# Performance work log

Hardware: AMD Instinct MI355X
Metric: run time of the kernel (lower is better)

## Reference

```python
"""Hybrid parallel-head-group backbone for a flow-matching generator over latent tokens.

Inputs:
  x     (BATCH, SEQ, D_MODEL)      noisy latent tokens on a flattened GRID_W-wide grid
  c     (BATCH, D_MODEL)           per-sample conditioning vector (timestep + pooled condition)
  ctx   (BATCH, CTX_LEN, D_MODEL)  context token sequence (un-noised prefix, no grid, no position)
  c_ctx (D_MODEL,)                 learned constant conditioning vector for context tokens
  per-layer weights stacked on a leading DEPTH axis.
Output:
  latent stream (BATCH, SEQ, D_MODEL) after DEPTH layers.

Each layer: adaLN-modulated input -> ONE combined input projection whose columns are
partitioned among three head groups (differential attention | short gated conv | 2-D Fourier)
-> concatenation -> ONE output projection -> gated DeepNorm post-LN residual; then a
squared-ReLU MLP with the same gated DeepNorm post-LN residual. Context tokens run through
the same weights (modulated by c_ctx) and read only context; latent tokens attend to all
context keys plus all latent keys in one softmax.
"""
import math
import jax, jax.numpy as jnp
from jax import lax

D_MODEL = 1024
BATCH = 2
SEQ = 16384
DEPTH = 4

GRID_W = 64
CTX_LEN = 256

N_ATT_HEADS = 4
ATT_HEAD_DIM = 64
ATT_V_DIM = 2 * ATT_HEAD_DIM
QK_WIDTH = N_ATT_HEADS * 2 * ATT_HEAD_DIM
ATT_WIDTH = N_ATT_HEADS * ATT_V_DIM
CONV_WIDTH = D_MODEL // 4
CONV_WIDTH_K = 3
FOURIER_WIDTH = D_MODEL // 4
FOURIER_GROUPS = 4
FOURIER_GROUP_DIM = FOURIER_WIDTH // FOURIER_GROUPS

MIX_WIDTH = ATT_WIDTH + CONV_WIDTH + FOURIER_WIDTH
IN_WIDTH = 2 * QK_WIDTH + ATT_WIDTH + 3 * CONV_WIDTH + FOURIER_WIDTH
SPLITS = (QK_WIDTH, 2 * QK_WIDTH, 2 * QK_WIDTH + ATT_WIDTH,
          2 * QK_WIDTH + ATT_WIDTH + CONV_WIDTH,
          2 * QK_WIDTH + ATT_WIDTH + 2 * CONV_WIDTH,
          2 * QK_WIDTH + ATT_WIDTH + 3 * CONV_WIDTH)

D_FF = 4 * D_MODEL
Q_BLOCK = 128
ROPE_BASE = 10000.0
LN_EPS = 1e-5
RMS_EPS = 1e-5
DEEPNORM_ALPHA = (2 * DEPTH) ** 0.25
DEEPNORM_BETA = (8 * DEPTH) ** -0.25


def layer_norm(x, g, b):
    xf = x.astype(jnp.float32)
    mu = jnp.mean(xf, axis=-1, keepdims=True)
    var = jnp.mean(jnp.square(xf - mu), axis=-1, keepdims=True)
    y = (xf - mu) * lax.rsqrt(var + LN_EPS)
    return (y * g.astype(jnp.float32) + b.astype(jnp.float32)).astype(x.dtype)


def rms_norm(x, w):
    xf = x.astype(jnp.float32)
    y = xf * lax.rsqrt(jnp.mean(jnp.square(xf), axis=-1, keepdims=True) + RMS_EPS)
    return (y * w.astype(jnp.float32)).astype(x.dtype)


def modulate(x, shift, scale):
    return x * (1.0 + scale) + shift


def axial_rope(x, rows, cols):
    half = ATT_HEAD_DIM // 2
    quarter = half // 2
    inv_freq = 1.0 / (ROPE_BASE ** (jnp.arange(0, half, 2, dtype=jnp.float32) / half))

    def rot(xa, pos):
        ang = pos.astype(jnp.float32)[:, None] * inv_freq[None, :]
        cos = jnp.cos(ang)[None, :, None, None, :].astype(xa.dtype)
        sin = jnp.sin(ang)[None, :, None, None, :].astype(xa.dtype)
        x1, x2 = xa[..., :quarter], xa[..., quarter:]
        return jnp.concatenate([x1 * cos - x2 * sin, x2 * cos + x1 * sin], axis=-1)

    return jnp.concatenate([rot(x[..., :half], rows), rot(x[..., half:], cols)], axis=-1)


def split_proj(p):
    B, L, _ = p.shape
    q, k, v, u, gb, gc, f = jnp.split(p, SPLITS, axis=-1)
    q = q.reshape(B, L, N_ATT_HEADS, 2, ATT_HEAD_DIM)
    k = k.reshape(B, L, N_ATT_HEADS, 2, ATT_HEAD_DIM)
    v = v.reshape(B, L, N_ATT_HEADS, ATT_V_DIM)
    return q, k, v, u, gb, gc, f


def diff_attention(q, k, v, lam):
    s = jnp.einsum('bqhpd,bkhpd->bhpqk', q, k).astype(jnp.float32) * (ATT_HEAD_DIM ** -0.5)
    p = jax.nn.softmax(s, axis=-1)
    a = p[:, :, 0] - lam * p[:, :, 1]
    return jnp.einsum('bhqk,bkhe->bqhe', a.astype(v.dtype), v)


def diff_attention_blocked(q, k, v, lam):
    B, L = q.shape[0], q.shape[1]
    nb = L // Q_BLOCK
    qb = q.reshape(B, nb, Q_BLOCK, N_ATT_HEADS, 2, ATT_HEAD_DIM).transpose(1, 0, 2, 3, 4, 5)
    out = lax.map(lambda qi: diff_attention(qi, k, v, lam), qb)
    return out.transpose(1, 0, 2, 3, 4).reshape(B, L, N_ATT_HEADS, ATT_V_DIM)


def diff_head_out(o, subln_w, lam_init):
    B, L = o.shape[0], o.shape[1]
    return (rms_norm(o, subln_w) * (1.0 - lam_init)).reshape(B, L, ATT_WIDTH)


def short_conv(u, gb, gc, w, b):
    z = gc * u
    y = lax.conv_general_dilated(z, w[:, None, :].astype(z.dtype), window_strides=(1,),
                                 padding=((1, 1),), dimension_numbers=('NWC', 'WIO', 'NWC'),
                                 feature_group_count=CONV_WIDTH)
    return gb * (y + b)


def fourier_mix(f):
    B, L, _ = f.shape
    fg = f.reshape(B, L, FOURIER_GROUPS, FOURIER_GROUP_DIM).astype(jnp.float32)
    F = jnp.fft.fftn(fg, axes=(1, 3), norm='ortho')
    return jnp.real(F).reshape(B, L, FOURIER_WIDTH).astype(f.dtype)


def squared_relu_mlp(h, w_up, w_down):
    return jnp.square(jax.nn.relu(h @ w_up)) @ w_down


def setup_inputs(seed: int = 0) -> dict:
    key = jax.random.key(seed)
    ks = jax.random.split(key, 20)
    f32 = jnp.float32
    D = D_MODEL
    x = jax.random.normal(ks[0], (BATCH, SEQ, D), f32)
    c = jax.random.normal(ks[1], (BATCH, D), f32)
    ctx = jax.random.normal(ks[2], (BATCH, CTX_LEN, D), f32)
    c_ctx = jax.random.normal(ks[3], (D,), f32)
    w_mod = jax.random.normal(ks[4], (DEPTH, D, 6 * D), f32) * D ** -0.5
    b_mod = jax.random.normal(ks[5], (DEPTH, 6 * D), f32) * 0.02
    col_scale = jnp.ones((IN_WIDTH,), f32).at[2 * QK_WIDTH:2 * QK_WIDTH + ATT_WIDTH].set(DEEPNORM_BETA)
    w_in = jax.random.normal(ks[6], (DEPTH, D, IN_WIDTH), f32) * D ** -0.5 * col_scale
    diff_lambda = jax.random.normal(ks[7], (DEPTH, 4, ATT_HEAD_DIM), f32) * 0.1
    subln_w = 1.0 + 0.02 * jax.random.normal(ks[8], (DEPTH, ATT_V_DIM), f32)
    conv_w = jax.random.normal(ks[9], (DEPTH, CONV_WIDTH_K, CONV_WIDTH), f32) * CONV_WIDTH_K ** -0.5
    conv_b = jax.random.normal(ks[10], (DEPTH, CONV_WIDTH), f32) * 0.02
    w_out = jax.random.normal(ks[11], (DEPTH, MIX_WIDTH, D), f32) * MIX_WIDTH ** -0.5 * DEEPNORM_BETA
    ln1_g = 1.0 + 0.02 * jax.random.normal(ks[12], (DEPTH, D), f32)
    ln1_b = 0.02 * jax.random.normal(ks[13], (DEPTH, D), f32)
    w_up = jax.random.normal(ks[14], (DEPTH, D, D_FF), f32) * D ** -0.5 * DEEPNORM_BETA
    w_down = jax.random.normal(ks[15], (DEPTH, D_FF, D), f32) * D_FF ** -0.5 * DEEPNORM_BETA
    ln2_g = 1.0 + 0.02 * jax.random.normal(ks[16], (DEPTH, D), f32)
    ln2_b = 0.02 * jax.random.normal(ks[17], (DEPTH, D), f32)
    return {"x": x, "c": c, "ctx": ctx, "c_ctx": c_ctx, "w_mod": w_mod, "b_mod": b_mod,
            "w_in": w_in, "diff_lambda": diff_lambda, "subln_w": subln_w, "conv_w": conv_w,
            "conv_b": conv_b, "w_out": w_out, "ln1_g": ln1_g, "ln1_b": ln1_b, "w_up": w_up,
            "w_down": w_down, "ln2_g": ln2_g, "ln2_b": ln2_b}


def reference(x, c, ctx, c_ctx, w_mod, b_mod, w_in, diff_lambda, subln_w, conv_w, conv_b,
              w_out, ln1_g, ln1_b, w_up, w_down, ln2_g, ln2_b):
    B, S, D = x.shape
    ROWS = S // GRID_W
    rows = jnp.repeat(jnp.arange(ROWS), GRID_W)
    cols = jnp.tile(jnp.arange(GRID_W), ROWS)
    silu_c = jax.nn.silu(c)
    silu_cc = jax.nn.silu(c_ctx)

    for l in range(DEPTH):
        last = l == DEPTH - 1
        mod_x = (silu_c @ w_mod[l] + b_mod[l])[:, None, :]
        mod_c = (silu_cc @ w_mod[l] + b_mod[l])[None, None, :]
        sh1, sc1, g1, sh2, sc2, g2 = jnp.split(mod_x, 6, axis=-1)
        csh1, csc1, cg1, csh2, csc2, cg2 = jnp.split(mod_c, 6, axis=-1)

        lam_init = 0.8 - 0.6 * math.exp(-0.3 * l)
        lam_p = diff_lambda[l].astype(jnp.float32)
        lam = (jnp.exp(jnp.sum(lam_p[0] * lam_p[1])) - jnp.exp(jnp.sum(lam_p[2] * lam_p[3]))
               + lam_init)

        px = modulate(x, sh1, sc1) @ w_in[l]
        pc = modulate(ctx, csh1, csc1) @ w_in[l]
        qx, kx, vx, ux, gbx, gcx, fx = split_proj(px)
        qc, kc, vc, uc, gbc, gcc, fc = split_proj(pc)
        qx = axial_rope(qx, rows, cols)
        kx = axial_rope(kx, rows, cols)
        k_all = jnp.concatenate([kc, kx], axis=1)
        v_all = jnp.concatenate([vc, vx], axis=1)

        ox = diff_attention_blocked(qx, k_all, v_all, lam)
        mix_x = jnp.concatenate([
            diff_head_out(ox, subln_w[l], lam_init),
            short_conv(ux, gbx, gcx, conv_w[l], conv_b[l]),
            fourier_mix(fx)], axis=-1) @ w_out[l]
        x = layer_norm(DEEPNORM_ALPHA * x + g1 * mix_x, ln1_g[l], ln1_b[l])

        x = layer_norm(DEEPNORM_ALPHA * x + g2 * squared_relu_mlp(modulate(x, sh2, sc2), w_up[l], w_down[l]),
                       ln2_g[l], ln2_b[l])

        if not last:
            oc = diff_attention(qc, kc, vc, lam)
            mix_c = jnp.concatenate([
                diff_head_out(oc, subln_w[l], lam_init),
                short_conv(uc, gbc, gcc, conv_w[l], conv_b[l]),
                fourier_mix(fc)], axis=-1) @ w_out[l]
            ctx = layer_norm(DEEPNORM_ALPHA * ctx + cg1 * mix_c, ln1_g[l], ln1_b[l])
            ctx = layer_norm(DEEPNORM_ALPHA * ctx + cg2 * squared_relu_mlp(modulate(ctx, csh2, csc2), w_up[l], w_down[l]),
                             ln2_g[l], ln2_b[l])
    return x
```

## Files before the change

### kernel.hip

```cpp
#include <hip/hip_runtime.h>
#include <hip/hip_cooperative_groups.h>
#include <cstdio>
#include <cstdint>
namespace cg = cooperative_groups;

constexpr int DM = 1024, NBATCH = 2, SEQ = 16384, DEPTH = 4, CTXL = 256;
constexpr int RPB = CTXL + SEQ;
constexpr int MROWS = NBATCH * RPB;
constexpr int NIN = 2560, DFF = 4096;
constexpr int C_Q = 0, C_K = 512, C_V = 1024, C_U = 1536, C_GB = 1792, C_GC = 2048, C_F = 2304;
constexpr float LN_EPS = 1e-5f, RMS_EPS = 1e-5f;
constexpr float DN_ALPHA = 1.681792830507429f;

constexpr size_t WS_WIN = 0;
constexpr size_t WS_WOUT = WS_WIN + (size_t)DEPTH * NIN * DM * 2;
constexpr size_t WS_WUP = WS_WOUT + (size_t)DEPTH * DM * DM * 2;
constexpr size_t WS_WDN = WS_WUP + (size_t)DEPTH * DFF * DM * 2;
constexpr size_t WS_SMALL = WS_WDN + (size_t)DEPTH * DM * DFF * 2;
constexpr size_t SM_MOD = 0;
constexpr size_t SM_ROPEC = SM_MOD + (size_t)DEPTH * 3 * 6144 * 4;
constexpr size_t SM_ROPES = SM_ROPEC + 256 * 16 * 4;
constexpr size_t SM_W0T = SM_ROPES + 256 * 16 * 4;
constexpr size_t SM_W1 = SM_W0T + 128 * 64 * 2;
constexpr size_t SM_W2 = SM_W1 + 256 * 256 * 2;
// ... 178 lines not shown
typedef unsigned u32x2 __attribute__((ext_vector_type(2)));
using pg8::cvt_pk_bf16;
__device__ __forceinline__ bf16_t f2bf(float f) { return (bf16_t)(cvt_pk_bf16(f, f) & 0xffffu); }
__device__ __forceinline__ float bf2f(unsigned v) { return __uint_as_float(v << 16); }
__device__ __forceinline__ float bflo(unsigned w) { return __uint_as_float(w << 16); }
__device__ __forceinline__ float bfhi(unsigned w) { return __uint_as_float(w & 0xffff0000u); }
__device__ __forceinline__ float wave_sum(float v) {
#pragma unroll
    for (int o = 1; o < 64; o <<= 1) v += __shfl_xor(v, o);
    return v;
}
__device__ __forceinline__ int crow(int r, int hi) { return (r & 3) + 8 * (r >> 2) + 4 * hi; }
__device__ __forceinline__ float* xrow2(float* out, unsigned char* ws, int m) {
    const int b = m / RPB, j = m - b * RPB;
    return j < CTXL ? (float*)(ws + WS_XC) + (size_t)(b * CTXL + j) * DM : out + ((size_t)b * SEQ + (j - CTXL)) * DM;
}
__device__ __forceinline__ const float* modvec2(const unsigned char* ws, int l, int m) {
    const int b = m / RPB, j = m - b * RPB; const int s = j < CTXL ? 2 : b;
    return (const float*)(ws + WS_SMALL + SM_MOD) + (size_t)(l * 3 + s) * 6144;
}
#define xrow(p, m) xrow2((p).out, (p).ws, (m))
#define modvec(p, l, m) modvec2((p).ws, (l), (m))

struct EpiIn {
    static constexpr bool PERM = false, AFTER_DRAIN = false;
    bf16_t* P; const float* rc; const float* rs;
    __device__ __forceinline__ void operator()(const f32x4 (&acc)[2][2][4][2], const pg8::Unit& u, int wr, int wc, int fr, int fq) const {
        const int tb = u.pm % 65;
        const bool rope = (tb != 0) && (u.pn < 4);
#pragma unroll
        for (int ai = 0; ai < 2; ++ai)
#pragma unroll
            for (int m = 0; m < 4; ++m) {
                const int lr = ai * 128 + wr * 64 + m * 16 + fr;
                bf16_t* rowp = P + ((size_t)u.pm * 256 + lr) * NIN + u.pn * 256 + wc * 32 + 4 * fq;
                const int t = (tb - 1) * 256 + lr;
                const int pos = (wc & 1) ? (t & 63) : (t >> 6);
                f32x4 cv = (f32x4){1.f, 1.f, 1.f, 1.f}, sv = (f32x4){0.f, 0.f, 0.f, 0.f};
                if (rope) { cv = *(const f32x4*)(rc + pos * 16 + 4 * fq); sv = *(const f32x4*)(rs + pos * 16 + 4 * fq); }
#pragma unroll
                for (int bj = 0; bj < 2; ++bj) {
                    const f32x4 v0 = acc[ai][bj][m][0], v1 = acc[ai][bj][m][1];
                    const f32x4 o0 = v0 * cv - v1 * sv, o1 = v1 * cv + v0 * sv;
                    u32x2 w0, w1; w0.x = cvt_pk_bf16(o0[0], o0[1]); w0.y = cvt_pk_bf16(o0[2], o0[3]); w1.x = cvt_pk_bf16(o1[0], o1[1]); w1.y = cvt_pk_bf16(o1[2], o1[3]);
                    *(u32x2*)(rowp + bj * 128) = w0; *(u32x2*)(rowp + bj * 128 + 16) = w1;
                }
            }
    }
};
struct EpiRes {
    static constexpr bool PERM = false, AFTER_DRAIN = false;
    float* out; unsigned char* ws; int l; int goff;
    __device__ __forceinline__ void operator()(const f32x4 (&acc)[2][2][4][2], const pg8::Unit& u, int wr, int wc, int fr, int fq) const {
        const float* gv = modvec2(ws, l, u.pm * 256) + goff;
        const int col0 = u.pn * 256 + wc * 32 + 4 * fq;
        f32x4 g[2][2];
#pragma unroll
        for (int bj = 0; bj < 2; ++bj)
#pragma unroll
            for (int n = 0; n < 2; ++n) g[bj][n] = *(const f32x4*)(gv + col0 + bj * 128 + n * 16);
        float* xb = xrow2(out, ws, u.pm * 256);
#pragma unroll
        for (int ai = 0; ai < 2; ++ai)
#pragma unroll
            for (int m = 0; m < 4; ++m) {
                float* rp = xb + (size_t)(ai * 128 + wr * 64 + m * 16 + fr) * DM + col0;
// ... 3 lines not shown
                    for (int n = 0; n < 2; ++n) { f32x4* q = (f32x4*)(rp + bj * 128 + n * 16); const f32x4 xv = *q; *q = xv * DN_ALPHA + g[bj][n] * acc[ai][bj][m][n]; }
            }
    }
};
struct EpiUp {
    static constexpr bool PERM = false, AFTER_DRAIN = false;
    bf16_t* HID;
    __device__ __forceinline__ void operator()(const f32x4 (&acc)[2][2][4][2], const pg8::Unit& u, int wr, int wc, int fr, int fq) const {
#pragma unroll
        for (int ai = 0; ai < 2; ++ai)
#pragma unroll
            for (int m = 0; m < 4; ++m) {
                bf16_t* rowp = HID + ((size_t)u.pm * 256 + ai * 128 + wr * 64 + m * 16 + fr) * DFF + u.pn * 256 + wc * 32 + 4 * fq;
#pragma unroll
                for (int bj = 0; bj < 2; ++bj)
#pragma unroll
                    for (int n = 0; n < 2; ++n) { f32x4 v = acc[ai][bj][m][n];
                        v[0] = fmaxf(v[0], 0.f); v[1] = fmaxf(v[1], 0.f); v[2] = fmaxf(v[2], 0.f); v[3] = fmaxf(v[3], 0.f); v = v * v;
                        u32x2 w; w.x = cvt_pk_bf16(v[0], v[1]); w.y = cvt_pk_bf16(v[2], v[3]); *(u32x2*)(rowp + bj * 128 + n * 16) = w; }
            }
    }
};

namespace att {
constexpr int NW = 8, QBLK = 32, KVBLK = 64;
constexpr float SCALE = 0.125f, THR = 8.f;
constexpr int LDQ = NIN, LDK = NIN, LDO = DM;
constexpr int SHM_V = KVBLK * 128 * 2, SHM_K = KVBLK * 64 * 2, SHM_ATTN = 2 * SHM_V + 2 * SHM_K + NW * 64 * 4;
#define KSWZ(row, colB) ((row) * 128 + ((colB) ^ (((row) & 7) << 4)))
#define SBAR() __builtin_amdgcn_sched_barrier(0)
__device__ __forceinline__ unsigned cvtpk(float lo, float hi) { unsigned r; asm volatile("v_cvt_pk_bf16_f32 %0, %1, %2" : "=v"(r) : "v"(lo), "v"(hi)); return r; }
__device__ __forceinline__ void partialSM(f32x16& p0, f32x16& p1, float& m_reg, float& mn, float& alpha) {
  constexpr float C = SCALE * 1.4426950408889634f;
  float pmax = p0[0];
#pragma unroll
  for (int r = 1; r < 16; ++r) pmax = fmaxf(pmax, p0[r]);
#pragma unroll
  for (int r = 0; r < 16; ++r) pmax = fmaxf(pmax, p1[r]);
  { auto rr = __builtin_amdgcn_permlane32_swap(__float_as_uint(pmax), __float_as_uint(pmax), false, false);
    pmax = fmaxf(__uint_as_float(rr[0]), __uint_as_float(rr[1])); }
  if (__builtin_expect(__all(pmax - m_reg <= THR / SCALE), 1)) { mn = m_reg; alpha = 1.f; }
  else { mn = fmaxf(m_reg, pmax); alpha = __builtin_amdgcn_exp2f((m_reg - mn) * C); m_reg = mn; }
  float mnC = -mn * C;
#pragma unroll
  for (int r = 0; r < 16; ++r) p0[r] = fmaf(p0[r], C, mnC);
#pragma unroll
  for (int r = 0; r < 16; ++r) p1[r] = fmaf(p1[r], C, mnC);
#pragma unroll
  for (int r = 0; r < 16; ++r) p0[r] = __builtin_amdgcn_exp2f(p0[r]);
}
__device__ __forceinline__ void finishSM(f32x16& p0, f32x16& p1, float alpha, float& l_reg, bf16x8& pa0, bf16x8& pa1, bf16x8& pa2, bf16x8& pa3) {
#pragma unroll
  for (int r = 0; r < 16; ++r) p1[r] = __builtin_amdgcn_exp2f(p1[r]);
  float ps = 0;
#pragma unroll
  for (int r = 0; r < 16; ++r) ps += p0[r];
#pragma unroll
  for (int r = 0; r < 16; ++r) ps += p1[r];
  { auto rr = __builtin_amdgcn_permlane32_swap(__float_as_uint(ps), __float_as_uint(ps), false, false);
    ps = __uint_as_float(rr[0]) + __uint_as_float(rr[1]); }
  l_reg = l_reg * alpha + ps;
#define PK4(P, BASE, OUT) do { unsigned a0 = cvtpk(P[BASE + 0], P[BASE + 1]), a1 = cvtpk(P[BASE + 2], P[BASE + 3]);   \
    unsigned b0 = cvtpk(P[BASE + 4], P[BASE + 5]), b1 = cvtpk(P[BASE + 6], P[BASE + 7]);                              \
    auto r0 = __builtin_amdgcn_permlane32_swap(a0, b0, false, false); auto r1 = __builtin_amdgcn_permlane32_swap(a1, b1, false, false); \
    u32x4 w = {r0[0], r1[0], r0[1], r1[1]}; OUT = *reinterpret_cast<bf16x8*>(&w); } while (0)
  PK4(p0, 0, pa0); PK4(p0, 8, pa1); PK4(p1, 0, pa2); PK4(p1, 8, pa3);
#undef PK4
}
__device__ __forceinline__ void qkt(f32x16& p0, f32x16& p1, const char* Ks, const bf16x8* qr, int r32, int hi) {
  p0 = f32x16{}; p1 = f32x16{};
#pragma unroll
  for (int d0 = 0; d0 < 4; ++d0) { const int cb = (d0 * 16 + hi * 8) * 2;
    bf16x8 b0 = *reinterpret_cast<const bf16x8*>(Ks + KSWZ(r32, cb));
    bf16x8 b1 = *reinterpret_cast<const bf16x8*>(Ks + KSWZ(32 + r32, cb));
    p0 = __builtin_amdgcn_mfma_f32_32x32x16_bf16(b0, qr[d0], p0, 0, 0, 0);
    p1 = __builtin_amdgcn_mfma_f32_32x32x16_bf16(b1, qr[d0], p1, 0, 0, 0); }
}
__device__ __forceinline__ int v_st(int k, int c) { const int kk = (k & ~0xC) | ((k & 4) << 1) | ((k & 8) >> 1); return ((kk >> 3) * 4 + (c >> 5)) * 512 + ((kk & 7) * 32 + (c & 31)) * 2; }
__device__ __forceinline__ int v_rd_base(int lane) { return ((lane & 3) << 3) | (((lane >> 2) & 3) << 6) | (((lane >> 4) & 1) << 5) | (((lane >> 5) & 1) << 8); }
constexpr int v_rd_off(int d0, int ks, int half) { return d0 * 512 + ks * 4096 + half * 2048; }
template <int OFF> __device__ __forceinline__ s16x4 tr_read(int vb) {
  s16x4 r; asm volatile("ds_read_b64_tr_b16 %0, %1 offset:%2" : "=&v"(r) : "v"(vb), "i"(OFF) : "memory"); return r;
}
template <int D0> __device__ __forceinline__ void pv_one(f32x16& od, int vb, bf16x8 pa0, bf16x8 pa1, bf16x8 pa2, bf16x8 pa3) {
  const s16x4 l0 = tr_read<v_rd_off(D0, 0, 0)>(vb), h0 = tr_read<v_rd_off(D0, 0, 1)>(vb), l1 = tr_read<v_rd_off(D0, 1, 0)>(vb), h1 = tr_read<v_rd_off(D0, 1, 1)>(vb);
  const s16x4 l2 = tr_read<v_rd_off(D0, 2, 0)>(vb), h2 = tr_read<v_rd_off(D0, 2, 1)>(vb), l3 = tr_read<v_rd_off(D0, 3, 0)>(vb), h3 = tr_read<v_rd_off(D0, 3, 1)>(vb);
  asm volatile("s_waitcnt lgkmcnt(0)" ::: "memory"); SBAR();
#define PK(L, H) (bf16x8){L[0], L[1], L[2], L[3], H[0], H[1], H[2], H[3]}
  od = __builtin_amdgcn_mfma_f32_32x32x16_bf16(pa0, PK(l0, h0), od, 0, 0, 0);
  od = __builtin_amdgcn_mfma_f32_32x32x16_bf16(pa1, PK(l1, h1), od, 0, 0, 0);
  od = __builtin_amdgcn_mfma_f32_32x32x16_bf16(pa2, PK(l2, h2), od, 0, 0, 0);
  od = __builtin_amdgcn_mfma_f32_32x32x16_bf16(pa3, PK(l3, h3), od, 0, 0, 0);
#undef PK
}
__device__ __forceinline__ void pv_d0(f32x16* o, int vb, bf16x8 pa0, bf16x8 pa1, bf16x8 pa2, bf16x8 pa3) {
  pv_one<0>(o[0], vb, pa0, pa1, pa2, pa3); pv_one<1>(o[1], vb, pa0, pa1, pa2, pa3); pv_one<2>(o[2], vb, pa0, pa1, pa2, pa3); pv_one<3>(o[3], vb, pa0, pa1, pa2, pa3);
}
__device__ __forceinline__ void attn_unit(const bf16_t* Qb, const bf16_t* Kh, const bf16_t* Vh, bf16_t* Ob, int seq, char* lds) {
  int tid_ = threadIdx.x; asm volatile("" : "+v"(tid_));
  const int tid = tid_, wid = tid >> 6, lane = tid & 63, r32 = lane & 31, hi = lane >> 5;
  char* V_lds = lds; char* K_lds = lds + 2 * SHM_V;
  float* ws = (float*)(lds + 2 * SHM_V + 2 * SHM_K) + wid * 64; float* li_l = ws; float* al_l = ws + 32;
  float m_reg = -1e30f, l_reg = 0; f32x16 o[4] = {}; bf16x8 qr[4];
  const bf16_t* Qw = Qb + (long)(wid * QBLK + r32) * LDQ + hi * 8;
#pragma unroll
  for (int d0 = 0; d0 < 4; ++d0) qr[d0] = *reinterpret_cast<const bf16x8*>(Qw + d0 * 16);
  const int sr = tid >> 4, sc = (tid & 15) * 8, vst0 = v_st(sr, sc), vst1 = v_st(32 + sr, sc);
  const int kr = tid >> 3, kc = (tid & 7) * 8, kst = KSWZ(kr, kc * 2);
  const int vb0 = (int)(uintptr_t)V_lds + v_rd_base(lane);
  struct { bf16x8 vs0, vs1, ks0; } sr_[2];
#define SLOAD(i, k0) do { sr_[i].vs0 = *reinterpret_cast<const bf16x8*>(&Vh[(long)((k0) + sr) * LDK + sc]); sr_[i].vs1 = *reinterpret_cast<const bf16x8*>(&Vh[(long)((k0) + 32 + sr) * LDK + sc]); \
    sr_[i].ks0 = *reinterpret_cast<const bf16x8*>(&Kh[(long)((k0) + kr) * LDK + kc]); } while (0)
#define SWRITE(b, i) do { *(bf16x8*)(V_lds + (b) * SHM_V + vst0) = sr_[i].vs0; *(bf16x8*)(V_lds + (b) * SHM_V + vst1) = sr_[i].vs1; \
    *(bf16x8*)(K_lds + (b) * SHM_K + kst) = sr_[i].ks0; } while (0)
#define SWAIT() asm volatile("s_waitcnt vmcnt(3)" ::: "memory")
#define RESC(a) do { if (__any((a) < 1.f)) { if (hi == 0) al_l[r32] = (a); asm volatile("s_waitcnt lgkmcnt(0)" ::: "memory"); \
    _Pragma("unroll") for (int d = 0; d < 4; ++d) _Pragma("unroll") for (int r = 0; r < 16; ++r) o[d][r] *= al_l[crow(r, hi)]; } } while (0)
  f32x16 pA0, pA1, pB0, pB1; float mnA, mnB, alA, alB; bf16x8 pa0, pa1, pa2, pa3; const int NT = seq / KVBLK;
  constexpr int SE = 0, SO = 1;
  SLOAD(SE, 0); asm volatile("s_waitcnt vmcnt(0)" ::: "memory"); SWRITE(0, SE); __syncthreads();
  qkt(pA0, pA1, K_lds, qr, r32, hi); partialSM(pA0, pA1, m_reg, mnA, alA);
  SLOAD(SO, KVBLK); if (2 < NT) SLOAD(SE, 2 * KVBLK);
  SWAIT(); SWRITE(1, SO); __syncthreads();
  for (int j = 1; j + 1 < NT; j += 2) {
    SBAR(); qkt(pB0, pB1, K_lds + SHM_K, qr, r32, hi);
    finishSM(pA0, pA1, alA, l_reg, pa0, pa1, pa2, pa3); SBAR();
    SLOAD(SO, (j + 2) * KVBLK); SBAR();
    pv_d0(o, vb0, pa0, pa1, pa2, pa3); partialSM(pB0, pB1, m_reg, mnB, alB);
    __syncthreads(); SWAIT(); SWRITE(0, SE);
    RESC(alB); __syncthreads();
    SBAR(); qkt(pA0, pA1, K_lds, qr, r32, hi);
    finishSM(pB0, pB1, alB, l_reg, pa0, pa1, pa2, pa3); SBAR();
    if (j + 3 < NT) SLOAD(SE, (j + 3) * KVBLK); SBAR();
    pv_d0(o, vb0 + SHM_V, pa0, pa1, pa2, pa3); partialSM(pA0, pA1, m_reg, mnA, alA);
    __syncthreads(); SWAIT(); SWRITE(1, SO);
    RESC(alA); __syncthreads();
  }
  SBAR(); qkt(pB0, pB1, K_lds + SHM_K, qr, r32, hi);
  finishSM(pA0, pA1, alA, l_reg, pa0, pa1, pa2, pa3); SBAR();
  pv_d0(o, vb0, pa0, pa1, pa2, pa3); partialSM(pB0, pB1, m_reg, mnB, alB);
  __syncthreads(); RESC(alB);
  finishSM(pB0, pB1, alB, l_reg, pa0, pa1, pa2, pa3); SBAR();
  pv_d0(o, vb0 + SHM_V, pa0, pa1, pa2, pa3);
  if (hi == 0) li_l[r32] = l_reg; asm volatile("s_waitcnt lgkmcnt(0)" ::: "memory");
  float rli[16];
#pragma unroll
  for (int r = 0; r < 16; ++r) rli[r] = __builtin_amdgcn_rcpf(li_l[crow(r, hi)]);
  bf16_t* Ow = Ob + (long)(wid * QBLK) * LDO;
#pragma unroll
  for (int r = 0; r < 16; ++r) { const int orow = crow(r, hi);
#pragma unroll
    for (int d0 = 0; d0 < 4; ++d0) Ow[(long)orow * LDO + d0 * 32 + r32] = f2bf(o[d0][r] * rli[r]); }
  __syncthreads();
#undef SLOAD
#undef SWRITE
#undef SWAIT
#undef RESC
}
#undef KSWZ
#undef SBAR
}

#define MFMA32(a, b, c) __builtin_amdgcn_mfma_f32_32x32x16_bf16(a, b, c, 0, 0, 0)
// ... 109 lines not shown
    ss += __shfl_xor(ss, 1); ss += __shfl_xor(ss, 2); ss += __shfl_xor(ss, 4); ss += __shfl_xor(ss, 8);
    const float rs = (1.f / sqrtf(ss * (1.f / 128.f) + RMS_EPS)) * one_m_li;
    const f32x4 w0 = *(const f32x4*)(subw + 8 * li), w1 = *(const f32x4*)(subw + 8 * li + 4);
    u32x4 w; w.x = cvt_pk_bf16(o[0] * rs * w0[0], o[1] * rs * w0[1]); w.y = cvt_pk_bf16(o[2] * rs * w0[2], o[3] * rs * w0[3]);
    w.z = cvt_pk_bf16(o[4] * rs * w1[0], o[5] * rs * w1[1]); w.w = cvt_pk_bf16(o[6] * rs * w1[2], o[7] * rs * w1[3]);
    *(u32x4*)(MIX + (size_t)m * DM + h * 128 + 8 * li) = w;
}

__device__ __forceinline__ void transpose_item(const float* W, int K, int N, bf16_t* WT, float* scr, int item, int lane) {
    const int nblk = N / 32, kb = item / nblk, nb = item % nblk, k0 = 64 * kb, n0 = 32 * nb;
#pragma unroll 8
    for (int i = 0; i < 32; ++i) { const int kk = 2 * i + (lane >> 5); scr[kk * 33 + (lane & 31)] = W[(size_t)(k0 + kk) * N + n0 + (lane & 31)]; }
    asm volatile("s_waitcnt lgkmcnt(0)" ::: "memory");
    const int c = lane & 7;
#pragma unroll
    for (int j = 0; j < 4; ++j) { const int n = (lane >> 3) + 8 * j; const float* s = scr + (8 * c) * 33 + n;
        u32x4 o; o.x = cvt_pk_bf16(s[0 * 33], s[1 * 33]); o.y = cvt_pk_bf16(s[2 * 33], s[3 * 33]); o.z = cvt_pk_bf16(s[4 * 33], s[5 * 33]); o.w = cvt_pk_bf16(s[6 * 33], s[7 * 33]);
        *(u32x4*)(WT + (size_t)(n0 + n) * K + k0 + 8 * c) = o; }
    asm volatile("s_waitcnt lgkmcnt(0)" ::: "memory");
}
__device__ __forceinline__ float siluf(float x) { return x / (1.f + expf(-x)); }

constexpr int LDS_BYTES = 131072 + 1024;
__global__ void __launch_bounds__(512, 2) mega_fwd(Params p) {
    extern __shared__ __attribute__((aligned(16))) unsigned char lds[];
    cg::grid_group grid = cg::this_grid();
    const int tid = threadIdx.x, lane = tid & 63, wid = __builtin_amdgcn_readfirstlane(tid >> 6);
    const int G = gridDim.x, gw = blockIdx.x * 8 + wid, NGW = G * 8;
    unsigned char* ws = p.ws;
    bf16_t* Wt_in = (bf16_t*)(ws + WS_WIN); bf16_t* Wt_out = (bf16_t*)(ws + WS_WOUT); bf16_t* Wt_up = (bf16_t*)(ws + WS_WUP); bf16_t* Wt_dn = (bf16_t*)(ws + WS_WDN);
    float* modv = (float*)(ws + WS_SMALL + SM_MOD); float* ropec = (float*)(ws + WS_SMALL + SM_ROPEC); float* ropes = (float*)(ws + WS_SMALL + SM_ROPES);
    bf16_t* W0T = (bf16_t*)(ws + WS_SMALL + SM_W0T); bf16_t* W1 = (bf16_t*)(ws + WS_SMALL + SM_W1); bf16_t* W2 = (bf16_t*)(ws + WS_SMALL + SM_W2); bf16_t* WC = (bf16_t*)(ws + WS_SMALL + SM_WC);
    f32x2* tw = (f32x2*)(ws + WS_SMALL + SM_TW);
    bf16_t* H = (bf16_t*)(ws + WS_H); bf16_t* MIX = (bf16_t*)(ws + WS_MIX);
    bf16_t* Pb = (bf16_t*)(ws + WS_R + R_P); bf16_t* OATT = (bf16_t*)(ws + WS_R + R_OATT); bf16_t* Zr = (bf16_t*)(ws + WS_R + R_ZR); bf16_t* Zi = (bf16_t*)(ws + WS_R + R_ZI);
    bf16_t* HID = (bf16_t*)(ws + WS_R);
    bf16_t* Ypr = (bf16_t*)(ws + WS_H); bf16_t* Ypi = (bf16_t*)(ws + WS_H + YP_PLANE);
    __attribute__((address_space(3))) unsigned char* lds3 = (__attribute__((address_space(3))) unsigned char*)lds;

    {
        float* scr = (float*)(lds + wid * 16384);
        constexpr int I_IN = (DM / 64) * (NIN / 32), I_OUT = (DM / 64) * (DM / 32), I_UP = (DM / 64) * (DFF / 32), I_DN = (DFF / 64) * (DM / 32), I_L = I_IN + I_OUT + I_UP + I_DN;
        for (int it = gw; it < DEPTH * I_L; it += NGW) {
            const int l = it / I_L; int r = it - l * I_L;
            if (r < I_IN) { transpose_item(p.w_in + (size_t)l * DM * NIN, DM, NIN, Wt_in + (size_t)l * NIN * DM, scr, r, lane); continue; } r -= I_IN;
            if (r < I_OUT) { transpose_item(p.w_out + (size_t)l * DM * DM, DM, DM, Wt_out + (size_t)l * DM * DM, scr, r, lane); continue; } r -= I_OUT;
// ... 32 lines not shown
        for (int i = gt; i < 256 * 512; i += NGT) { const int k = i >> 9, col = i & 511; const int t = col & 255, pi = col >> 8;
            const float fr = (float)((k * t) & 255) * (1.f / 256.f); WC[i] = f2bf((pi == 0 ? __builtin_amdgcn_cosf(fr) : __builtin_amdgcn_sinf(fr)) * 0.0625f); }
        for (int i = gt; i < 128 * 128; i += NGT) { const int k1 = i >> 7, t2 = i & 127; const float fr = (float)(k1 * t2) * (1.f / 16384.f);
            tw[i] = (f32x2){__builtin_amdgcn_cosf(fr), __builtin_amdgcn_sinf(fr)}; }
    }
    grid.sync();
    for (int m = gw; m < MROWS; m += NGW) {
        const int b = m / RPB, j = m - b * RPB;
        const float* src = j < CTXL ? p.ctx + (size_t)(b * CTXL + j) * DM : p.x + ((size_t)b * SEQ + (j - CTXL)) * DM;
        float* xr = xrow(p, m); const float* mv = modvec(p, 0, m);
        f32x4 v[4];
#pragma unroll
        for (int q = 0; q < 4; ++q) v[q] = *((const f32x4*)src + lane + 64 * q);
#pragma unroll
        for (int q = 0; q < 4; ++q) { *((f32x4*)xr + lane + 64 * q) = v[q];
            const f32x4 a = *((const f32x4*)mv + lane + 64 * q), c = *((const f32x4*)(mv + DM) + lane + 64 * q); const f32x4 y = v[q] * (c + 1.0f) + a;
            u32x2 w; w.x = cvt_pk_bf16(y[0], y[1]); w.y = cvt_pk_bf16(y[2], y[3]); *((u32x2*)(H + (size_t)m * DM) + lane + 64 * q) = w; }
    }
    grid.sync();

#define PHASE_IDS() int tid_ = threadIdx.x; asm volatile("" : "+v"(tid_)); const int lane = tid_ & 63, wid = __builtin_amdgcn_readfirstlane(tid_ >> 6); const int gw = blockIdx.x * 8 + wid; (void)lane; (void)gw
#pragma nounroll
    for (int l = 0; l < DEPTH; ++l) {
        { pg8::Gemm g{H, Wt_in + (size_t)l * NIN * DM, MROWS, NIN, DM}; pg8::StaticOrder S; S.init(MROWS, NIN, G, (int)blockIdx.x);
          EpiIn E{Pb, ropec, ropes};
          pg8::gemm_phase<EpiIn, pg8::StaticOrder, true, true>(lds3, g, S, E); }
        grid.sync();
        {
            PHASE_IDS();
            for (int uidx = blockIdx.x; uidx < 1024 + 16; uidx += G) {
                int b, h, pm_, qrow0, seq;
                if (uidx < 1024) { const int w = uidx & 255, i = uidx >> 8; const int xg = w & 7, li = w >> 3; b = xg >> 2; h = xg & 3; pm_ = i >> 1; const int qb = (i & 1) * 32 + li;
                    qrow0 = b * RPB + CTXL + qb * 256; seq = RPB; }
                else { const int c = uidx - 1024; b = c >> 3; h = (c >> 1) & 3; pm_ = c & 1; qrow0 = b * RPB; seq = CTXL; }
                const size_t krow0 = (size_t)b * RPB;
                att::attn_unit(Pb + (size_t)qrow0 * NIN + C_Q + h * 128 + pm_ * 64, Pb + krow0 * NIN + C_K + h * 128 + pm_ * 64, Pb + krow0 * NIN + C_V + h * 128,
                               OATT + (size_t)qrow0 * DM + h * 256 + pm_ * 128, seq, (char*)lds);
            }
            const float* cw = p.conv_w + (size_t)l * 3 * 256; const float* cbv = p.conv_b + (size_t)l * 256;
            for (int m = gw; m < MROWS; m += NGW) conv_row(Pb, cw, cbv, MIX, m, lane);
            for (int t = gw; t < (MROWS / 32) * 4; t += NGW) four_stage0(Pb, W0T, Zr, Zi, t >> 2, t & 3, lane);
        }
        grid.sync();
        {
            PHASE_IDS();
            for (int t = gw; t < NBATCH * 1024; t += NGW) four_stage1(Zr, Zi, W1, tw, Ypr, Ypi, t >> 10, t & 1023, lane);
            for (int t = gw; t < NBATCH * 8; t += NGW) four_ctx(Zr, Zi, WC, MIX, t >> 3, t & 7, lane);
            const float* lp = p.diff_lambda + (size_t)l * 256;
            const float s1 = wave_sum(lp[lane] * lp[64 + lane]), s2 = wave_sum(lp[128 + lane] * lp[192 + lane]);
            const float lam_init = 0.8f - 0.6f * expf(-0.3f * (float)l);
            const float lam = expf(s1) - expf(s2) + lam_init;
            const float* subw = p.subln_w + (size_t)l * 128;
            for (int m = gw; m < MROWS; m += NGW) combine_row(OATT, subw, lam, 1.f - lam_init, MIX, m, lane);
        }
        grid.sync();
        { PHASE_IDS(); for (int t = gw; t < NBATCH * 128 * 8; t += NGW) four_stage2(Ypr, Ypi, W2, MIX, t >> 10, (t >> 3) & 127, t & 7, lane); }
        grid.sync();
        { pg8::Gemm g{MIX, Wt_out + (size_t)l * DM * DM, MROWS, DM, DM}; pg8::StaticOrder S; S.init(MROWS, DM, G, (int)blockIdx.x);
          EpiRes E{p.out, p.ws, l, 2048};
          pg8::gemm_phase<EpiRes, pg8::StaticOrder, true, true>(lds3, g, S, E); }
        grid.sync();
        { PHASE_IDS(); for (int m = gw; m < MROWS; m += NGW) { const float* mv = modvec(p, l, m);
            ln_mod_row(xrow(p, m), p.ln1_g + (size_t)l * DM, p.ln1_b + (size_t)l * DM, mv + 3072, mv + 4096, H + (size_t)m * DM, lane, true); } }
        grid.sync();
        { pg8::Gemm g{H, Wt_up + (size_t)l * DFF * DM, MROWS, DFF, DM}; pg8::StaticOrder S; S.init(MROWS, DFF, G, (int)blockIdx.x);
          EpiUp E{HID};
          pg8::gemm_phase<EpiUp, pg8::StaticOrder, true, true>(lds3, g, S, E); }
        grid.sync();
        { pg8::Gemm g{HID, Wt_dn + (size_t)l * DM * DFF, MROWS, DM, DFF}; pg8::StaticOrder S; S.init(MROWS, DM, G, (int)blockIdx.x);
          EpiRes E{p.out, p.ws, l, 5120};
          pg8::gemm_phase<EpiRes, pg8::StaticOrder, true, true>(lds3, g, S, E); }
        grid.sync();
        { PHASE_IDS(); for (int m = gw; m < MROWS; m += NGW) { const bool more = (l + 1 < DEPTH); const float* mv = modvec(p, more ? l + 1 : l, m);
            ln_mod_row(xrow(p, m), p.ln2_g + (size_t)l * DM, p.ln2_b + (size_t)l * DM, more ? mv : nullptr, mv + DM, H + (size_t)m * DM, lane, true); } }
        if (l + 1 < DEPTH) grid.sync();
    }
}

extern "C" void kernel_launch(void* const* d_in, const int* in_sizes, int n_in, void* d_out, int out_size, void* d_ws, size_t ws_size, hipStream_t stream) {
    static int grid = 0;
    if (grid == 0) {
        if (n_in != 18 || out_size != NBATCH * SEQ * DM || ws_size < WS_END) { fprintf(stderr, "kernel_launch: unexpected shapes (n_in %d out %d ws %zu)\n", n_in, out_size, ws_size); grid = -1; return; }
        int dev = 0, cus = 0, per_cu = 0;
        hipGetDevice(&dev); hipDeviceGetAttribute(&cus, hipDeviceAttributeMultiprocessorCount, dev);
        if (hipFuncSetAttribute((const void*)mega_fwd, hipFuncAttributeMaxDynamicSharedMemorySize, LDS_BYTES) != hipSuccess) { fprintf(stderr, "kernel_launch: hipFuncSetAttribute failed\n"); grid = -1; return; }
        hipOccupancyMaxActiveBlocksPerMultiprocessor(&per_cu, (const void*)mega_fwd, 512, LDS_BYTES);
        (void)hipGetLastError();
        if (per_cu < 1) per_cu = 1;
        grid = cus;
        if (grid <= 0) grid = 256;
    }
    if (grid < 0) return;
    Params p{};
    const float** f = (const float**)&p;
// ... 7 lines not shown
```

Before: 14.21 ms.

## Split context rows into small GEMM, prescale Q, and streamline attention softmax

The large GEMMs now iterate only over latent-row tiles through a remapping order. Context rows go through a separate split-K MFMA GEMM that is skipped on the last layer, where context outputs are unused, so those tiles are not computed. Q is prescaled by softmax scale times log2e in the projection epilogue, which lets attention fold the running-max subtraction into the MFMA accumulator init. The change also adds a first-tile softmax specialization, a different K LDS swizzle, pairwise max/sum reductions, and leftover REP loop scaffolding set to 1. The separate context GEMM is simple and unpipelined, and prescaling before bf16 rounding slightly changes numerics.

```diff
diff --git a/kernel.hip b/kernel.hip
--- a/kernel.hip
+++ b/kernel.hip
@@ -224,6 +224,7 @@
 #define xrow(p, m) xrow2((p).out, (p).ws, (m))
 #define modvec(p, l, m) modvec2((p).ws, (l), (m))
 
+constexpr float QSCALE = 0.125f * 1.4426950408889634f;
 struct EpiIn {
     static constexpr bool PERM = false, AFTER_DRAIN = false;
     bf16_t* P; const float* rc; const float* rs;
@@ -243,7 +244,8 @@
 #pragma unroll
                 for (int bj = 0; bj < 2; ++bj) {
                     const f32x4 v0 = acc[ai][bj][m][0], v1 = acc[ai][bj][m][1];
-                    const f32x4 o0 = v0 * cv - v1 * sv, o1 = v1 * cv + v0 * sv;
+                    f32x4 o0 = v0 * cv - v1 * sv, o1 = v1 * cv + v0 * sv;
+                    if (u.pn < 2) { o0 = o0 * QSCALE; o1 = o1 * QSCALE; }
                     u32x2 w0, w1; w0.x = cvt_pk_bf16(o0[0], o0[1]); w0.y = cvt_pk_bf16(o0[2], o0[3]); w1.x = cvt_pk_bf16(o1[0], o1[1]); w1.y = cvt_pk_bf16(o1[2], o1[3]);
                     *(u32x2*)(rowp + bj * 128) = w0; *(u32x2*)(rowp + bj * 128 + 16) = w1;
                 }
@@ -293,41 +295,91 @@
     }
 };
 
+struct XOrder {
+    pg8::StaticOrder S;
+    __device__ __forceinline__ void init(int N, int G, int c) { S.init(NBATCH * SEQ, N, G, c); }
+    __device__ __forceinline__ bool next(int i, pg8::Unit& u) const { if (!S.next(i, u)) return false; u.pm += 1 + (u.pm >= 64 ? 1 : 0); return true; }
+    __device__ __forceinline__ void a_ready(const pg8::Unit&) const {}
+    __device__ __forceinline__ void done(const pg8::Unit&) const {}
+};
+template <class F>
+__device__ __forceinline__ void ctx_gemm(const bf16_t* A, int lda, const bf16_t* Bt, int K, int nct, unsigned char* lds, const F& epi) {
+    int tid_ = threadIdx.x; asm volatile("" : "+v"(tid_));
+    const int lane = tid_ & 63, wid = __builtin_amdgcn_readfirstlane(tid_ >> 6), r = lane & 31, h = lane >> 5, kq = wid & 3, tp = wid >> 2;
+    float* red = (float*)lds;
+    const int ntile = 16 * nct, Kq = K >> 2;
+    for (int t = blockIdx.x; 2 * t < ntile; t += gridDim.x) {
+        const int T = 2 * t + tp, rt = T & 15, ct = T >> 4;
+        const int row0 = (rt >> 3) * RPB + (rt & 7) * 32;
+        const bf16_t* ap = A + (size_t)(row0 + r) * lda + kq * Kq + 8 * h;
+        const bf16_t* bp = Bt + (size_t)(32 * ct + r) * K + kq * Kq + 8 * h;
+        f32x16 acc = {};
+#pragma unroll 8
+        for (int k = 0; k < Kq; k += 16) { const bf16x8 a = *(const bf16x8*)(ap + k), b = *(const bf16x8*)(bp + k); acc = __builtin_amdgcn_mfma_f32_32x32x16_bf16(a, b, acc, 0, 0, 0); }
+        if (kq != 0) {
+#pragma unroll
+            for (int reg = 0; reg < 16; ++reg) red[((tp * 4 + kq) * 16 + reg) * 64 + lane] = acc[reg];
+        }
+        __syncthreads();
+        if (kq == 0) {
+#pragma unroll
+            for (int reg = 0; reg < 16; ++reg) acc[reg] += red[((tp * 4 + 1) * 16 + reg) * 64 + lane] + red[((tp * 4 + 2) * 16 + reg) * 64 + lane] + red[((tp * 4 + 3) * 16 + reg) * 64 + lane];
+            epi(acc, row0, 32 * ct, r, h);
+        }
+        __syncthreads();
+    }
+}
+struct CEpiIn { bf16_t* P;
+    __device__ __forceinline__ void operator()(const f32x16& acc, int row0, int col0, int r, int h) const { const int col = col0 + r; const float sc = col < 512 ? QSCALE : 1.f;
+#pragma unroll
+        for (int reg = 0; reg < 16; ++reg) P[(size_t)(row0 + crow(reg, h)) * NIN + col] = f2bf(acc[reg] * sc); } };
+struct CEpiRes { float* out; unsigned char* ws; int l; int goff;
+    __device__ __forceinline__ void operator()(const f32x16& acc, int row0, int col0, int r, int h) const { const int col = col0 + r;
+        const float g = ((const float*)(ws + WS_SMALL + SM_MOD))[(size_t)(l * 3 + 2) * 6144 + goff + col];
+#pragma unroll
+        for (int reg = 0; reg < 16; ++reg) { float* xp = xrow2(out, ws, row0 + crow(reg, h)) + col; *xp = *xp * DN_ALPHA + g * acc[reg]; } } };
+struct CEpiUp { bf16_t* HID;
+    __device__ __forceinline__ void operator()(const f32x16& acc, int row0, int col0, int r, int h) const { const int col = col0 + r;
+#pragma unroll
+        for (int reg = 0; reg < 16; ++reg) { const float v = fmaxf(acc[reg], 0.f); HID[(size_t)(row0 + crow(reg, h)) * DFF + col] = f2bf(v * v); } } };
+
 namespace att {
 constexpr int NW = 8, QBLK = 32, KVBLK = 64;
 constexpr float SCALE = 0.125f, THR = 8.f;
 constexpr int LDQ = NIN, LDK = NIN, LDO = DM;
 constexpr int SHM_V = KVBLK * 128 * 2, SHM_K = KVBLK * 64 * 2, SHM_ATTN = 2 * SHM_V + 2 * SHM_K + NW * 64 * 4;
-#define KSWZ(row, colB) ((row) * 128 + ((colB) ^ (((row) & 7) << 4)))
+#define KSWZ(row, colB) ((row) * 128 + ((colB) ^ ((((row) >> 1) & 7) << 4)))
 #define SBAR() __builtin_amdgcn_sched_barrier(0)
 __device__ __forceinline__ unsigned cvtpk(float lo, float hi) { unsigned r; asm volatile("v_cvt_pk_bf16_f32 %0, %1, %2" : "=v"(r) : "v"(lo), "v"(hi)); return r; }
-__device__ __forceinline__ void partialSM(f32x16& p0, f32x16& p1, float& m_reg, float& mn, float& alpha) {
-  constexpr float C = SCALE * 1.4426950408889634f;
-  float pmax = p0[0];
-#pragma unroll
-  for (int r = 1; r < 16; ++r) pmax = fmaxf(pmax, p0[r]);
-#pragma unroll
-  for (int r = 0; r < 16; ++r) pmax = fmaxf(pmax, p1[r]);
+constexpr float THRL = THR * 1.4426950408889634f;
+template <bool FIRST>
+__device__ __forceinline__ void partialSM(f32x16& p0, f32x16& p1, float& m_reg, f32x16& negm, float& alpha) {
+  float a = fmaxf(fmaxf(p0[0], p0[1]), p1[0]), b = fmaxf(fmaxf(p0[2], p0[3]), p1[1]); a = fmaxf(fmaxf(a, p1[2]), p1[3]);
+#pragma unroll
+  for (int r = 4; r < 16; r += 4) { a = fmaxf(fmaxf(a, p0[r]), p0[r + 1]); b = fmaxf(fmaxf(b, p0[r + 2]), p0[r + 3]); a = fmaxf(fmaxf(a, p1[r]), p1[r + 1]); b = fmaxf(fmaxf(b, p1[r + 2]), p1[r + 3]); }
+  float pmax = fmaxf(a, b);
   { auto rr = __builtin_amdgcn_permlane32_swap(__float_as_uint(pmax), __float_as_uint(pmax), false, false);
     pmax = fmaxf(__uint_as_float(rr[0]), __uint_as_float(rr[1])); }
-  if (__builtin_expect(__all(pmax - m_reg <= THR / SCALE), 1)) { mn = m_reg; alpha = 1.f; }
-  else { mn = fmaxf(m_reg, pmax); alpha = __builtin_amdgcn_exp2f((m_reg - mn) * C); m_reg = mn; }
-  float mnC = -mn * C;
-#pragma unroll
-  for (int r = 0; r < 16; ++r) p0[r] = fmaf(p0[r], C, mnC);
-#pragma unroll
-  for (int r = 0; r < 16; ++r) p1[r] = fmaf(p1[r], C, mnC);
+  if (!FIRST && __builtin_expect(__all(pmax <= THRL), 1)) { alpha = 1.f; }
+  else { const float dl = FIRST ? pmax : fmaxf(pmax, 0.f); m_reg += dl; alpha = FIRST ? 1.f : __builtin_amdgcn_exp2f(-dl);
+#pragma unroll
+    for (int r = 0; r < 16; ++r) { p0[r] -= dl; p1[r] -= dl; }
+    const float nm = -m_reg;
+#pragma unroll
+    for (int r = 0; r < 16; ++r) negm[r] = nm;
+    asm volatile("" : "+v"(negm)); }
 #pragma unroll
   for (int r = 0; r < 16; ++r) p0[r] = __builtin_amdgcn_exp2f(p0[r]);
 }
 __device__ __forceinline__ void finishSM(f32x16& p0, f32x16& p1, float alpha, float& l_reg, bf16x8& pa0, bf16x8& pa1, bf16x8& pa2, bf16x8& pa3) {
 #pragma unroll
   for (int r = 0; r < 16; ++r) p1[r] = __builtin_amdgcn_exp2f(p1[r]);
-  float ps = 0;
-#pragma unroll
-  for (int r = 0; r < 16; ++r) ps += p0[r];
-#pragma unroll
-  for (int r = 0; r < 16; ++r) ps += p1[r];
+  f32x2 s2 = (f32x2){p0[0], p0[1]};
+#pragma unroll
+  for (int r = 2; r < 16; r += 2) s2 += (f32x2){p0[r], p0[r + 1]};
+#pragma unroll
+  for (int r = 0; r < 16; r += 2) s2 += (f32x2){p1[r], p1[r + 1]};
+  float ps = s2.x + s2.y;
   { auto rr = __builtin_amdgcn_permlane32_swap(__float_as_uint(ps), __float_as_uint(ps), false, false);
     ps = __uint_as_float(rr[0]) + __uint_as_float(rr[1]); }
   l_reg = l_reg * alpha + ps;
@@ -338,14 +390,13 @@
   PK4(p0, 0, pa0); PK4(p0, 8, pa1); PK4(p1, 0, pa2); PK4(p1, 8, pa3);
 #undef PK4
 }
-__device__ __forceinline__ void qkt(f32x16& p0, f32x16& p1, const char* Ks, const bf16x8* qr, int r32, int hi) {
-  p0 = f32x16{}; p1 = f32x16{};
+__device__ __forceinline__ void qkt(f32x16& p0, f32x16& p1, const char* Ks, const bf16x8* qr, const f32x16& negm, int r32, int hi) {
 #pragma unroll
   for (int d0 = 0; d0 < 4; ++d0) { const int cb = (d0 * 16 + hi * 8) * 2;
     bf16x8 b0 = *reinterpret_cast<const bf16x8*>(Ks + KSWZ(r32, cb));
     bf16x8 b1 = *reinterpret_cast<const bf16x8*>(Ks + KSWZ(32 + r32, cb));
-    p0 = __builtin_amdgcn_mfma_f32_32x32x16_bf16(b0, qr[d0], p0, 0, 0, 0);
-    p1 = __builtin_amdgcn_mfma_f32_32x32x16_bf16(b1, qr[d0], p1, 0, 0, 0); }
+    if (d0 == 0) { p0 = __builtin_amdgcn_mfma_f32_32x32x16_bf16(b0, qr[0], negm, 0, 0, 0); p1 = __builtin_amdgcn_mfma_f32_32x32x16_bf16(b1, qr[0], negm, 0, 0, 0); }
+    else { p0 = __builtin_amdgcn_mfma_f32_32x32x16_bf16(b0, qr[d0], p0, 0, 0, 0); p1 = __builtin_amdgcn_mfma_f32_32x32x16_bf16(b1, qr[d0], p1, 0, 0, 0); } }
 }
 __device__ __forceinline__ int v_st(int k, int c) { const int kk = (k & ~0xC) | ((k & 4) << 1) | ((k & 8) >> 1); return ((kk >> 3) * 4 + (c >> 5)) * 512 + ((kk & 7) * 32 + (c & 31)) * 2; }
 __device__ __forceinline__ int v_rd_base(int lane) { return ((lane & 3) << 3) | (((lane >> 2) & 3) << 6) | (((lane >> 4) & 1) << 5) | (((lane >> 5) & 1) << 8); }
@@ -372,7 +423,7 @@
   const int tid = tid_, wid = tid >> 6, lane = tid & 63, r32 = lane & 31, hi = lane >> 5;
   char* V_lds = lds; char* K_lds = lds + 2 * SHM_V;
   float* ws = (float*)(lds + 2 * SHM_V + 2 * SHM_K) + wid * 64; float* li_l = ws; float* al_l = ws + 32;
-  float m_reg = -1e30f, l_reg = 0; f32x16 o[4] = {}; bf16x8 qr[4];
+  float m_reg = 0.f, l_reg = 0; f32x16 o[4] = {}; bf16x8 qr[4]; f32x16 negm = f32x16{}; asm volatile("" : "+v"(negm));
   const bf16_t* Qw = Qb + (long)(wid * QBLK + r32) * LDQ + hi * 8;
 #pragma unroll
   for (int d0 = 0; d0 < 4; ++d0) qr[d0] = *reinterpret_cast<const bf16x8*>(Qw + d0 * 16);
@@ -387,29 +438,29 @@
 #define SWAIT() asm volatile("s_waitcnt vmcnt(3)" ::: "memory")
 #define RESC(a) do { if (__any((a) < 1.f)) { if (hi == 0) al_l[r32] = (a); asm volatile("s_waitcnt lgkmcnt(0)" ::: "memory"); \
     _Pragma("unroll") for (int d = 0; d < 4; ++d) _Pragma("unroll") for (int r = 0; r < 16; ++r) o[d][r] *= al_l[crow(r, hi)]; } } while (0)
-  f32x16 pA0, pA1, pB0, pB1; float mnA, mnB, alA, alB; bf16x8 pa0, pa1, pa2, pa3; const int NT = seq / KVBLK;
+  f32x16 pA0, pA1, pB0, pB1; float alA, alB; bf16x8 pa0, pa1, pa2, pa3; const int NT = seq / KVBLK;
   constexpr int SE = 0, SO = 1;
   SLOAD(SE, 0); asm volatile("s_waitcnt vmcnt(0)" ::: "memory"); SWRITE(0, SE); __syncthreads();
-  qkt(pA0, pA1, K_lds, qr, r32, hi); partialSM(pA0, pA1, m_reg, mnA, alA);
+  qkt(pA0, pA1, K_lds, qr, negm, r32, hi); partialSM<true>(pA0, pA1, m_reg, negm, alA);
   SLOAD(SO, KVBLK); if (2 < NT) SLOAD(SE, 2 * KVBLK);
   SWAIT(); SWRITE(1, SO); __syncthreads();
   for (int j = 1; j + 1 < NT; j += 2) {
-    SBAR(); qkt(pB0, pB1, K_lds + SHM_K, qr, r32, hi);
+    SBAR(); qkt(pB0, pB1, K_lds + SHM_K, qr, negm, r32, hi);
     finishSM(pA0, pA1, alA, l_reg, pa0, pa1, pa2, pa3); SBAR();
     SLOAD(SO, (j + 2) * KVBLK); SBAR();
-    pv_d0(o, vb0, pa0, pa1, pa2, pa3); partialSM(pB0, pB1, m_reg, mnB, alB);
+    pv_d0(o, vb0, pa0, pa1, pa2, pa3); partialSM<false>(pB0, pB1, m_reg, negm, alB);
     __syncthreads(); SWAIT(); SWRITE(0, SE);
     RESC(alB); __syncthreads();
-    SBAR(); qkt(pA0, pA1, K_lds, qr, r32, hi);
+    SBAR(); qkt(pA0, pA1, K_lds, qr, negm, r32, hi);
     finishSM(pB0, pB1, alB, l_reg, pa0, pa1, pa2, pa3); SBAR();
     if (j + 3 < NT) SLOAD(SE, (j + 3) * KVBLK); SBAR();
-    pv_d0(o, vb0 + SHM_V, pa0, pa1, pa2, pa3); partialSM(pA0, pA1, m_reg, mnA, alA);
+    pv_d0(o, vb0 + SHM_V, pa0, pa1, pa2, pa3); partialSM<false>(pA0, pA1, m_reg, negm, alA);
     __syncthreads(); SWAIT(); SWRITE(1, SO);
     RESC(alA); __syncthreads();
   }
-  SBAR(); qkt(pB0, pB1, K_lds + SHM_K, qr, r32, hi);
+  SBAR(); qkt(pB0, pB1, K_lds + SHM_K, qr, negm, r32, hi);
   finishSM(pA0, pA1, alA, l_reg, pa0, pa1, pa2, pa3); SBAR();
-  pv_d0(o, vb0, pa0, pa1, pa2, pa3); partialSM(pB0, pB1, m_reg, mnB, alB);
+  pv_d0(o, vb0, pa0, pa1, pa2, pa3); partialSM<false>(pB0, pB1, m_reg, negm, alB);
   __syncthreads(); RESC(alB);
   finishSM(pB0, pB1, alB, l_reg, pa0, pa1, pa2, pa3); SBAR();
   pv_d0(o, vb0 + SHM_V, pa0, pa1, pa2, pa3);
@@ -565,6 +616,7 @@
 __device__ __forceinline__ float siluf(float x) { return x / (1.f + expf(-x)); }
 
 constexpr int LDS_BYTES = 131072 + 1024;
+constexpr int REP_ATT = 1, REP_MIXB = 1, REP_CD = 1;
 __global__ void __launch_bounds__(512, 2) mega_fwd(Params p) {
     extern __shared__ __attribute__((aligned(16))) unsigned char lds[];
     cg::grid_group grid = cg::this_grid();
@@ -643,12 +695,14 @@
 #define PHASE_IDS() int tid_ = threadIdx.x; asm volatile("" : "+v"(tid_)); const int lane = tid_ & 63, wid = __builtin_amdgcn_readfirstlane(tid_ >> 6); const int gw = blockIdx.x * 8 + wid; (void)lane; (void)gw
 #pragma nounroll
     for (int l = 0; l < DEPTH; ++l) {
-        { pg8::Gemm g{H, Wt_in + (size_t)l * NIN * DM, MROWS, NIN, DM}; pg8::StaticOrder S; S.init(MROWS, NIN, G, (int)blockIdx.x);
+        { pg8::Gemm g{H, Wt_in + (size_t)l * NIN * DM, MROWS, NIN, DM}; XOrder S; S.init(NIN, G, (int)blockIdx.x);
           EpiIn E{Pb, ropec, ropes};
-          pg8::gemm_phase<EpiIn, pg8::StaticOrder, true, true>(lds3, g, S, E); }
+          pg8::gemm_phase<EpiIn, XOrder, true, true>(lds3, g, S, E);
+          ctx_gemm(H, DM, Wt_in + (size_t)l * NIN * DM, DM, NIN / 32, lds, CEpiIn{Pb}); }
         grid.sync();
         {
             PHASE_IDS();
+            for (int rep = 0; rep < REP_ATT; ++rep)
             for (int uidx = blockIdx.x; uidx < 1024 + 16; uidx += G) {
                 int b, h, pm_, qrow0, seq;
                 if (uidx < 1024) { const int w = uidx & 255, i = uidx >> 8; const int xg = w & 7, li = w >> 3; b = xg >> 2; h = xg & 3; pm_ = i >> 1; const int qb = (i & 1) * 32 + li;
@@ -659,10 +713,12 @@
                                OATT + (size_t)qrow0 * DM + h * 256 + pm_ * 128, seq, (char*)lds);
             }
             const float* cw = p.conv_w + (size_t)l * 3 * 256; const float* cbv = p.conv_b + (size_t)l * 256;
+            for (int rep = 0; rep < REP_MIXB; ++rep) {
             for (int m = gw; m < MROWS; m += NGW) conv_row(Pb, cw, cbv, MIX, m, lane);
-            for (int t = gw; t < (MROWS / 32) * 4; t += NGW) four_stage0(Pb, W0T, Zr, Zi, t >> 2, t & 3, lane);
+            for (int t = gw; t < (MROWS / 32) * 4; t += NGW) four_stage0(Pb, W0T, Zr, Zi, t >> 2, t & 3, lane); }
         }
         grid.sync();
+        for (int rep = 0; rep < REP_CD; ++rep) {
         {
             PHASE_IDS();
             for (int t = gw; t < NBATCH * 1024; t += NGW) four_stage1(Zr, Zi, W1, tw, Ypr, Ypi, t >> 10, t & 1023, lane);
@@ -677,20 +733,24 @@
         grid.sync();
         { PHASE_IDS(); for (int t = gw; t < NBATCH * 128 * 8; t += NGW) four_stage2(Ypr, Ypi, W2, MIX, t >> 10, (t >> 3) & 127, t & 7, lane); }
         grid.sync();
-        { pg8::Gemm g{MIX, Wt_out + (size_t)l * DM * DM, MROWS, DM, DM}; pg8::StaticOrder S; S.init(MROWS, DM, G, (int)blockIdx.x);
+        }
+        { pg8::Gemm g{MIX, Wt_out + (size_t)l * DM * DM, MROWS, DM, DM}; XOrder S; S.init(DM, G, (int)blockIdx.x);
           EpiRes E{p.out, p.ws, l, 2048};
-          pg8::gemm_phase<EpiRes, pg8::StaticOrder, true, true>(lds3, g, S, E); }
+          pg8::gemm_phase<EpiRes, XOrder, true, true>(lds3, g, S, E);
+          if (l + 1 < DEPTH) ctx_gemm(MIX, DM, Wt_out + (size_t)l * DM * DM, DM, DM / 32, lds, CEpiRes{p.out, p.ws, l, 2048}); }
         grid.sync();
         { PHASE_IDS(); for (int m = gw; m < MROWS; m += NGW) { const float* mv = modvec(p, l, m);
             ln_mod_row(xrow(p, m), p.ln1_g + (size_t)l * DM, p.ln1_b + (size_t)l * DM, mv + 3072, mv + 4096, H + (size_t)m * DM, lane, true); } }
         grid.sync();
-        { pg8::Gemm g{H, Wt_up + (size_t)l * DFF * DM, MROWS, DFF, DM}; pg8::StaticOrder S; S.init(MROWS, DFF, G, (int)blockIdx.x);
+        { pg8::Gemm g{H, Wt_up + (size_t)l * DFF * DM, MROWS, DFF, DM}; XOrder S; S.init(DFF, G, (int)blockIdx.x);
           EpiUp E{HID};
-          pg8::gemm_phase<EpiUp, pg8::StaticOrder, true, true>(lds3, g, S, E); }
+          pg8::gemm_phase<EpiUp, XOrder, true, true>(lds3, g, S, E);
+          if (l + 1 < DEPTH) ctx_gemm(H, DM, Wt_up + (size_t)l * DFF * DM, DM, DFF / 32, lds, CEpiUp{HID}); }
         grid.sync();
-        { pg8::Gemm g{HID, Wt_dn + (size_t)l * DM * DFF, MROWS, DM, DFF}; pg8::StaticOrder S; S.init(MROWS, DM, G, (int)blockIdx.x);
+        { pg8::Gemm g{HID, Wt_dn + (size_t)l * DM * DFF, MROWS, DM, DFF}; XOrder S; S.init(DM, G, (int)blockIdx.x);
           EpiRes E{p.out, p.ws, l, 5120};
-          pg8::gemm_phase<EpiRes, pg8::StaticOrder, true, true>(lds3, g, S, E); }
+          pg8::gemm_phase<EpiRes, XOrder, true, true>(lds3, g, S, E);
+          if (l + 1 < DEPTH) ctx_gemm(HID, DFF, Wt_dn + (size_t)l * DM * DFF, DFF, DM / 32, lds, CEpiRes{p.out, p.ws, l, 5120}); }
         grid.sync();
         { PHASE_IDS(); for (int m = gw; m < MROWS; m += NGW) { const bool more = (l + 1 < DEPTH); const float* mv = modvec(p, more ? l + 1 : l, m);
             ln_mod_row(xrow(p, m), p.ln2_g + (size_t)l * DM, p.ln2_b + (size_t)l * DM, more ? mv : nullptr, mv + DM, H + (size_t)m * DM, lane, true); } }
```

New measurement: 13.59 ms. 1.05x faster.
